# Kernel optimization log

Hardware: AMD Instinct MI355X
Metric: run time of the kernel (lower is better)

The kernel has to match this reference:

```python
"""Hybrid decoder layer (Hymba-style parallel head groups) with DeepNorm post-normalisation.

Per layer i (post-norm, alpha = (2*DEPTH)**0.25):
  h <- LN_a(alpha*h + 0.5*SwiGLU_1(h))                 macaron half-step FFN
  u  = h @ W_in                                         single combined projection, columns split by head group
  att = MoBA block-sparse causal attention (16 heads) with shared T5 relative-position bias
  rw  = RWKV-7 time mixing (16 heads, 64x64 matrix state per head)
  h <- LN_b(alpha*h + concat(att, rw) @ W_out)
  h <- LN_c(alpha*h + 0.5*SwiGLU_2(h))                 macaron half-step FFN
  h <- LN_d(alpha*h + sigmoid(h @ W_g + b_g) * (p[i] @ W_p))   per-layer input embedding

Inputs: x (BATCH, SEQ, D_MODEL), p (DEPTH, BATCH, SEQ, 256), per-layer parameters stacked on a
leading DEPTH axis, one relative-bias table (32, 16) shared by all layers.
Output: (BATCH, SEQ, D_MODEL).
"""
import math
import jax
import jax.numpy as jnp
from jax import lax

D_MODEL = 2048
BATCH = 2
SEQ = 4096
DEPTH = 1

HEAD_DIM = 64
ATT_HEADS = 16
RWKV_HEADS = 16
ATT_WIDTH = ATT_HEADS * HEAD_DIM
RWKV_WIDTH = RWKV_HEADS * HEAD_DIM
MIX_WIDTH = ATT_WIDTH + RWKV_WIDTH
MOBA_BLOCK = 256
MOBA_TOPK = 3
Q_CHUNK = 128
REL_BUCKETS = 32
REL_MAX_DIST = 128
DECAY_LORA = 64
AAA_LORA = 64
GATE_LORA = 160
RWKV_COLS = 3 * RWKV_WIDTH + DECAY_LORA + AAA_LORA + GATE_LORA
IN_COLS = 3 * ATT_WIDTH + RWKV_COLS
D_FF = 5632
PLE_DIM = 256
LN_EPS = 1e-5
GN_EPS = 64e-5
NEG = -1e30
DEEPNORM_ALPHA = (2 * DEPTH) ** 0.25
DEEPNORM_BETA = (8 * DEPTH) ** -0.25


def layer_norm(x, g, b):
    xf = x.astype(jnp.float32)
    mu = xf.mean(-1, keepdims=True)
    var = jnp.square(xf - mu).mean(-1, keepdims=True)
    return (xf - mu) * lax.rsqrt(var + LN_EPS) * g + b


def swiglu(x, w_gate, w_up, w_down):
    return (jax.nn.silu(x @ w_gate) * (x @ w_up)) @ w_down


def rel_bucket(dist):
    max_exact = REL_BUCKETS // 2
    n = jnp.maximum(dist, 0)
    nf = jnp.maximum(n, 1).astype(jnp.float32)
    large = max_exact + (jnp.log(nf / max_exact) / math.log(REL_MAX_DIST / max_exact)
                         * (REL_BUCKETS - max_exact)).astype(jnp.int32)
    large = jnp.minimum(large, REL_BUCKETS - 1)
    return jnp.where(n < max_exact, n, large)


def moba_attention(q, k, v, rel_bias):
    B, H, S, Dh = q.shape
    nb = -(-S // MOBA_BLOCK)
    pad = nb * MOBA_BLOCK - S
    kp = jnp.pad(k, ((0, 0), (0, 0), (0, pad), (0, 0)))
    vp = jnp.pad(v, ((0, 0), (0, 0), (0, pad), (0, 0)))
    k_blk = kp.reshape(B, H, nb, MOBA_BLOCK, Dh)
    v_blk = vp.reshape(B, H, nb, MOBA_BLOCK, Dh)
    k_mean = k_blk.mean(axis=3)
    topk = min(MOBA_TOPK, nb)
    bias_hb = rel_bias.T.astype(jnp.float32)
    head_idx = jnp.arange(H)[None, :, None, None, None]
    offs = jnp.arange(MOBA_BLOCK)
    scale = Dh ** -0.5
    gather = jax.vmap(jax.vmap(lambda blocks, idx: blocks[idx]))

    def chunk(c):
        q0 = c * Q_CHUNK
        qc = lax.dynamic_slice_in_dim(q, q0, Q_CHUNK, axis=2)
        q_pos = q0 + jnp.arange(Q_CHUNK)
        own = q0 // MOBA_BLOCK
        gate = jnp.einsum('bhqd,bhnd->bhqn', qc, k_mean)
        gate = jnp.where(jnp.arange(nb) < own, gate, -jnp.inf)
        _, sel = lax.top_k(gate, topk)
        sel_ok = jnp.arange(topk) < own
        ks = gather(k_blk, sel)
        vs = gather(v_blk, sel)
        s_sel = jnp.einsum('bhqd,bhqnld->bhqnl', qc, ks) * scale
        k_pos_sel = sel[..., None] * MOBA_BLOCK + offs
        b_sel = bias_hb[head_idx, rel_bucket(q_pos[None, None, :, None, None] - k_pos_sel)]
        s_sel = jnp.where(sel_ok[:, None], s_sel + b_sel, NEG)
        k_own = lax.dynamic_slice_in_dim(kp, own * MOBA_BLOCK, MOBA_BLOCK, axis=2)
        v_own = lax.dynamic_slice_in_dim(vp, own * MOBA_BLOCK, MOBA_BLOCK, axis=2)
        dist_own = q_pos[:, None] - (own * MOBA_BLOCK + offs)[None, :]
        s_own = jnp.einsum('bhqd,bhld->bhql', qc, k_own) * scale
        s_own = jnp.where(dist_own >= 0, s_own + bias_hb[:, rel_bucket(dist_own)], NEG)
        n_sel = topk * MOBA_BLOCK
        logits = jnp.concatenate([s_sel.reshape(B, H, Q_CHUNK, n_sel), s_own], axis=-1)
        probs = jax.nn.softmax(logits, axis=-1)
        p_sel = probs[..., :n_sel].reshape(B, H, Q_CHUNK, topk, MOBA_BLOCK)
        p_own = probs[..., n_sel:]
        return (jnp.einsum('bhqnl,bhqnld->bhqd', p_sel, vs)
                + jnp.einsum('bhql,bhld->bhqd', p_own, v_own))

    outs = lax.map(chunk, jnp.arange(S // Q_CHUNK))
    return outs.transpose(1, 2, 0, 3, 4).reshape(B, H, S, Dh)


def rwkv7_time_mix(u, shift_mix, w0, w2, a0, a2, g2, k_k, k_a, r_k, gn_g, gn_b):
    u = u.astype(jnp.float32)
    B, S, _ = u.shape
    H, N, C = RWKV_HEADS, HEAD_DIM, RWKV_WIDTH
    prev = jnp.pad(u, ((0, 0), (1, 0), (0, 0)))[:, :-1]
    u = u + (prev - u) * shift_mix
    r = u[..., 0:C]
    k = u[..., C:2 * C]
    v = u[..., 2 * C:3 * C]
    wd = u[..., 3 * C:3 * C + DECAY_LORA]
    ad = u[..., 3 * C + DECAY_LORA:3 * C + DECAY_LORA + AAA_LORA]
    gd = u[..., 3 * C + DECAY_LORA + AAA_LORA:]
    w_log = -jax.nn.softplus(-(w0 + jnp.tanh(wd) @ w2)) - 0.5
    decay = jnp.exp(-jnp.exp(w_log))
    a = jax.nn.sigmoid(a0 + ad @ a2)
    g = jax.nn.sigmoid(gd) @ g2
    kk = (k * k_k).reshape(B, S, H, N)
    kk = kk / jnp.maximum(jnp.linalg.norm(kk, axis=-1, keepdims=True), 1e-12)
    k = k * (1.0 + (a - 1.0) * k_a)
    hd = lambda t: t.reshape(B, S, H, N)
    r_h, k_h, v_h, w_h, a_h = hd(r), hd(k), hd(v), hd(decay), hd(a)

    def step(state, inp):
        r_t, w_t, k_t, v_t, aa_t, bb_t = inp
        sa = jnp.einsum('bhij,bhj->bhi', state, aa_t)
        state = (state * w_t[:, :, None, :] + sa[..., None] * bb_t[:, :, None, :]
                 + v_t[..., None] * k_t[:, :, None, :])
        return state, jnp.einsum('bhij,bhj->bhi', state, r_t)

    xs = tuple(t.transpose(1, 0, 2, 3) for t in (r_h, w_h, k_h, v_h, -kk, kk * a_h))
    _, ys = lax.scan(step, jnp.zeros((B, H, N, N), jnp.float32), xs)
    y = ys.transpose(1, 0, 2, 3)
    mu = y.mean(-1, keepdims=True)
    var = jnp.square(y - mu).mean(-1, keepdims=True)
    y = ((y - mu) * lax.rsqrt(var + GN_EPS)).reshape(B, S, C) * gn_g + gn_b
    bonus = (r_h * k_h * r_k).sum(-1, keepdims=True) * v_h
    return (y + bonus.reshape(B, S, C)) * g


def setup_inputs(seed: int = 0) -> dict:
    key = jax.random.key(seed)
    ks = iter(jax.random.split(key, 40))
    nrm = lambda shape, s: jax.random.normal(next(ks), shape, jnp.float32) * s
    gain = lambda shape: 1.0 + nrm(shape, 0.02)
    L = DEPTH
    col_scale = jnp.concatenate([
        jnp.ones((2 * ATT_WIDTH,), jnp.float32),
        jnp.full((ATT_WIDTH,), DEEPNORM_BETA, jnp.float32),
        jnp.ones((2 * RWKV_WIDTH,), jnp.float32),
        jnp.full((RWKV_WIDTH,), DEEPNORM_BETA, jnp.float32),
        jnp.ones((DECAY_LORA + AAA_LORA + GATE_LORA,), jnp.float32)])
    return {
        "x": nrm((BATCH, SEQ, D_MODEL), 1.0),
        "p": nrm((DEPTH, BATCH, SEQ, PLE_DIM), 1.0),
        "ffn1_w_gate": nrm((L, D_MODEL, D_FF), D_MODEL ** -0.5),
        "ffn1_w_up": nrm((L, D_MODEL, D_FF), D_MODEL ** -0.5),
        "ffn1_w_down": nrm((L, D_FF, D_MODEL), DEEPNORM_BETA * D_FF ** -0.5),
        "ln1_g": gain((L, D_MODEL)),
        "ln1_b": nrm((L, D_MODEL), 0.02),
        "w_in": nrm((L, D_MODEL, IN_COLS), D_MODEL ** -0.5) * col_scale,
        "rel_bias": nrm((REL_BUCKETS, ATT_HEADS), 0.5),
        "shift_mix": jax.random.uniform(next(ks), (L, RWKV_COLS), jnp.float32),
        "decay_w0": jax.random.uniform(next(ks), (L, RWKV_WIDTH), jnp.float32, -6.0, 1.0),
        "decay_w2": nrm((L, DECAY_LORA, RWKV_WIDTH), 0.5 * DECAY_LORA ** -0.5),
        "a_a0": nrm((L, RWKV_WIDTH), 0.1),
        "a_a2": nrm((L, AAA_LORA, RWKV_WIDTH), 0.5 * AAA_LORA ** -0.5),
        "gate_g2": nrm((L, GATE_LORA, RWKV_WIDTH), GATE_LORA ** -0.5),
        "k_k": 0.85 + nrm((L, RWKV_WIDTH), 0.05),
        "k_a": 1.0 + nrm((L, RWKV_WIDTH), 0.05),
        "r_k": nrm((L, RWKV_HEADS, HEAD_DIM), 0.1),
        "gn_g": gain((L, RWKV_WIDTH)),
        "gn_b": nrm((L, RWKV_WIDTH), 0.02),
        "w_out": nrm((L, MIX_WIDTH, D_MODEL), DEEPNORM_BETA * MIX_WIDTH ** -0.5),
        "ln2_g": gain((L, D_MODEL)),
        "ln2_b": nrm((L, D_MODEL), 0.02),
        "ffn2_w_gate": nrm((L, D_MODEL, D_FF), D_MODEL ** -0.5),
        "ffn2_w_up": nrm((L, D_MODEL, D_FF), D_MODEL ** -0.5),
        "ffn2_w_down": nrm((L, D_FF, D_MODEL), DEEPNORM_BETA * D_FF ** -0.5),
        "ln3_g": gain((L, D_MODEL)),
        "ln3_b": nrm((L, D_MODEL), 0.02),
        "ple_w_up": nrm((L, PLE_DIM, D_MODEL), DEEPNORM_BETA * PLE_DIM ** -0.5),
        "ple_w_gate": nrm((L, D_MODEL, D_MODEL), D_MODEL ** -0.5),
        "ple_b_gate": nrm((L, D_MODEL), 0.02),
        "ln4_g": gain((L, D_MODEL)),
        "ln4_b": nrm((L, D_MODEL), 0.02),
    }


def reference(x, p, ffn1_w_gate, ffn1_w_up, ffn1_w_down, ln1_g, ln1_b, w_in, rel_bias,
              shift_mix, decay_w0, decay_w2, a_a0, a_a2, gate_g2, k_k, k_a, r_k, gn_g, gn_b,
              w_out, ln2_g, ln2_b, ffn2_w_gate, ffn2_w_up, ffn2_w_down, ln3_g, ln3_b,
              ple_w_up, ple_w_gate, ple_b_gate, ln4_g, ln4_b):
    B, S, _ = x.shape
    h = x.astype(jnp.float32)
    alpha = DEEPNORM_ALPHA
    for i in range(DEPTH):
        h = layer_norm(alpha * h + 0.5 * swiglu(h, ffn1_w_gate[i], ffn1_w_up[i], ffn1_w_down[i]),
                       ln1_g[i], ln1_b[i])
        u = (h @ w_in[i]).astype(jnp.float32)
        heads = lambda t: t.reshape(B, S, ATT_HEADS, HEAD_DIM).transpose(0, 2, 1, 3)
        q = heads(u[..., 0:ATT_WIDTH])
        k = heads(u[..., ATT_WIDTH:2 * ATT_WIDTH])
        v = heads(u[..., 2 * ATT_WIDTH:3 * ATT_WIDTH])
        att = moba_attention(q, k, v, rel_bias)
        att = att.transpose(0, 2, 1, 3).reshape(B, S, ATT_WIDTH)
        rw = rwkv7_time_mix(u[..., 3 * ATT_WIDTH:], shift_mix[i], decay_w0[i], decay_w2[i],
                            a_a0[i], a_a2[i], gate_g2[i], k_k[i], k_a[i], r_k[i], gn_g[i], gn_b[i])
        mix = jnp.concatenate([att, rw], axis=-1) @ w_out[i]
        h = layer_norm(alpha * h + mix, ln2_g[i], ln2_b[i])
        h = layer_norm(alpha * h + 0.5 * swiglu(h, ffn2_w_gate[i], ffn2_w_up[i], ffn2_w_down[i]),
                       ln3_g[i], ln3_b[i])
        e = p[i].astype(jnp.float32) @ ple_w_up[i]
        gate = jax.nn.sigmoid(h @ ple_w_gate[i] + ple_b_gate[i])
        h = layer_norm(alpha * h + gate * e, ln4_g[i], ln4_b[i])
    return h.astype(x.dtype)
```

## Files before the change

### kernel.hip

```cpp
#include <hip/hip_runtime.h>
#include <cstdio>
#include <cstdint>
namespace pg8 {
#define PG8_LAS __attribute__((address_space(3)))
typedef unsigned short bf16_t;
typedef short bf16x8 __attribute__((ext_vector_type(8)));
typedef float f32x4 __attribute__((ext_vector_type(4)));
typedef unsigned u32x4 __attribute__((ext_vector_type(4)));
constexpr int BM = 256, BK = 64, HALF = 128, HTB = HALF * BK * 2  , STAGE_BYTES = 8 * HTB, NXCD = 8, WGM = 8;

__host__ __device__ __forceinline__ int lds_byte(int r, int c) { const int st = (r >> 4) * 2 + (c >> 5), rr = r & 15, cc = c & 31, ob = rr * 64 + cc * 2; return st * 1024 + (ob ^ (((ob >> 9) & 1) << 5)); }
__host__ __device__ __forceinline__ void stage_rc(int b, int& R, int& C) { const int st = b / 1024, sb = b % 1024, swz = sb ^ (((sb >> 9) & 1) << 5); R = (st >> 1) * 16 + swz / 64; C = (st & 1) * 32 + (swz % 64) / 2; }
__host__ __device__ __forceinline__ int perm32(int rho) { const int n = rho >> 4, i = rho & 15; return 8 * (i >> 2) + 4 * n + (i & 3); }

struct Unit { int pm, pn; };
struct Gemm { const bf16_t* A; const bf16_t* Bt; int M, N, K; };

struct StaticOrder {
    int nM, nN, nwg, G, c;
    __host__ __device__ void init(int M, int N, int G_, int c_) { nM = M / BM; nN = N / BM; nwg = nM * nN; G = G_; c = c_; }
    __host__ __device__ bool next(int i, Unit& u) const {
        const long L = (long)i * G + c; if (L >= nwg) return false;
        int wgid = (int)L; { const int q = nwg / NXCD, r = nwg % NXCD, xcd = wgid % NXCD, off = wgid / NXCD; wgid = (xcd < r ? xcd * (q + 1) : r * (q + 1) + (xcd - r) * q) + off; }
        const int nig = WGM * nN, gid = wgid / nig, fm = gid * WGM, gsz = (nM - fm) < WGM ? (nM - fm) : WGM;
// ... 346 lines not shown
constexpr int BATCH = 2, SEQ = 4096, DM = 2048, M = BATCH * SEQ;
constexpr int DFF = 5632, NGU = 2 * DFF;
constexpr int INC = 6432, INP = 6656;
constexpr int AW = 1024, RW = 1024, NH = 16, HD = 64;
constexpr int PLE = 256;
constexpr int UQ = 0, UK = 1024, UV = 2048, UR = 3072;
constexpr float LN_EPS = 1e-5f, GN_EPS = 64e-5f;
constexpr float ALPHA = 1.189207115002721f;
constexpr float LOG2E = 1.4426950408889634f;

constexpr size_t MiB = 1u << 20;
constexpr size_t WS_CTL = 0, CTL_ZERO_BYTES = 1 * MiB;
constexpr size_t WS_WGU = 2 * MiB;
constexpr size_t WS_WD = 46 * MiB;
constexpr size_t WS_WIN = 68 * MiB;
constexpr size_t WS_WOUT = 94 * MiB;
constexpr size_t WS_WPG = 102 * MiB;
constexpr size_t WS_WPU = 110 * MiB;
constexpr size_t WS_SMALL = 111 * MiB;
constexpr size_t WS_XB = 112 * MiB;
constexpr size_t WS_BIG = 144 * MiB;
constexpr size_t WS_MIX = 248 * MiB;
constexpr size_t WS_SCAN = 280 * MiB;
constexpr size_t WS_PB = 392 * MiB;
constexpr size_t WS_END = 396 * MiB;
constexpr size_t SM_W2T = 0, SM_A2T = 131072, SM_G2T = 262144, SM_KMEAN = 655360;
constexpr size_t WS_BONUS = 1 * MiB;
static_assert(SM_G2T + 1024 * 192 * 2 <= SM_KMEAN && SM_KMEAN + 2 * 16 * 16 * 64 * 2 <= MiB, "small map");
constexpr int CW_TMO = 0, CW_BAR = 4096, CW_QUEUE = 8192;
constexpr size_t WS_STATS = 65536, WS_CVEC = 262144, WS_GB = 425984;
static_assert(WS_STATS + 3 * 2 * (size_t)M * 4 <= WS_CVEC && WS_CVEC + 2 * (size_t)(INP + NGU + DM) * 4 <= CTL_ZERO_BYTES, "control region map");

constexpr int RING_BYTES = 131072;
constexpr int LDSCTL_OFF = RING_BYTES, MISC_OFF = LDSCTL_OFF + 320;
constexpr int LDS_BYTES = 147456;

#define GAS __attribute__((address_space(1)))
#define LAS __attribute__((address_space(3)))
typedef unsigned short bf16;
typedef unsigned v4u __attribute__((ext_vector_type(4)));
typedef unsigned v2u __attribute__((ext_vector_type(2)));
typedef float f32x4 __attribute__((ext_vector_type(4)));
typedef float f32x16 __attribute__((ext_vector_type(16)));
typedef short bf16x8 __attribute__((ext_vector_type(8)));
typedef short s16x4 __attribute__((ext_vector_type(4)));
typedef GAS unsigned gu32;
// ... 96 lines not shown
    LDS_WAIT(); asm volatile("" ::: "memory");
    const int c = lane & 7;
    float gg[8], bb[8];
    if (LNF) { const f32x4 g0 = *(const GAS f32x4*)(gk + k0 + 8 * c), g1 = *(const GAS f32x4*)(gk + k0 + 8 * c + 4), b0 = *(const GAS f32x4*)(bk + k0 + 8 * c), b1 = *(const GAS f32x4*)(bk + k0 + 8 * c + 4);
#pragma unroll
        for (int i = 0; i < 4; ++i) { gg[i] = g0[i]; gg[4 + i] = g1[i]; bb[i] = b0[i]; bb[4 + i] = b1[i]; } }
#pragma unroll
    for (int j = 0; j < 4; ++j) { const int n = (lane >> 3) + 8 * j; const LAS float* s = scr + (8 * c) * 33 + n;
        float w[8];
#pragma unroll
        for (int i = 0; i < 8; ++i) w[i] = s[i * 33];
        float s1 = 0.f, s2 = 0.f;
        if (LNF) {
#pragma unroll
            for (int i = 0; i < 8; ++i) { s2 += bb[i] * w[i]; w[i] *= gg[i]; } }
        v4u o; o.x = pk2(w[0], w[1]); o.y = pk2(w[2], w[3]); o.z = pk2(w[4], w[5]); o.w = pk2(w[6], w[7]);
        *(GAS v4u*)(WT + (size_t)(orow0 + n) * ldo + k0 + 8 * c) = o;
        if (LNF) { s1 = (bflo(o.x) + bfhi(o.x)) + (bflo(o.y) + bfhi(o.y)) + (bflo(o.z) + bfhi(o.z)) + (bflo(o.w) + bfhi(o.w));
            s1 += __shfl_xor(s1, 1); s2 += __shfl_xor(s2, 1); s1 += __shfl_xor(s1, 2); s2 += __shfl_xor(s2, 2); s1 += __shfl_xor(s1, 4); s2 += __shfl_xor(s2, 4);
            if (c == 0) { atomicAdd(c1 + orow0 + n, s1); atomicAdd(c2 + orow0 + n, s2); } } }
    LDS_WAIT(); asm volatile("" ::: "memory");
}
template <bool LNF = false>
__device__ __forceinline__ void transpose_job(Frame& F, const float* W, int Kvalid, int Kpad, int N, bf16* WT, int ldo, int mode, int& base, const float* gk = nullptr, const float* bk = nullptr, float* c1 = nullptr, float* c2 = nullptr) {
    LAS float* scr = (LAS float*)(F.lds + F.wave * 16384);
    const int gw = F.bid * NWAVES + F.wave, NGW = F.G * NWAVES;
    const int nblk = N / 32, items = (Kpad / 64) * nblk;
    const int first = (gw - base % NGW + NGW) % NGW;
#define TR_DECODE(it, k0_, n0_, orow_) const int k0_ = 64 * ((it) / nblk), n0_ = 32 * ((it) % nblk), orow_ = (mode == 0) ? n0_ : ((n0_ >> 7) * 256 + (mode == 2 ? 128 : 0) + (n0_ & 127))
    TrItem A, B;
    int it = first;
    if (it < items) { TR_DECODE(it, k0, n0, orow); (void)orow; tr_load(A, W, Kvalid, N, k0, n0, F.lane); }
    while (it < items) {
        { const int nx = it + NGW; if (nx < items) { TR_DECODE(nx, k1, n1, orow1); (void)orow1; tr_load(B, W, Kvalid, N, k1, n1, F.lane); }
          TR_DECODE(it, k0, n0, orow); (void)n0; tr_store<LNF>(A, WT, ldo, orow, scr, k0, F.lane, gk, bk, c1, c2); it = nx; }
        if (it >= items) break;
        { const int nx = it + NGW; if (nx < items) { TR_DECODE(nx, k1, n1, orow1); (void)orow1; tr_load(A, W, Kvalid, N, k1, n1, F.lane); }
          TR_DECODE(it, k0, n0, orow); (void)n0; tr_store<LNF>(B, WT, ldo, orow, scr, k0, F.lane, gk, bk, c1, c2); it = nx; }
    }
#undef TR_DECODE
    base += items;
}
__device__ __forceinline__ void convert_bf16(Frame& F, const float* src, bf16* dst, size_t n) {
    const size_t gt = (size_t)F.bid * NT + F.tid, NGT = (size_t)F.G * NT, n8 = n / 8;
    for (size_t i = gt; i < n8; i += 4 * NGT) { f32x4 a[4], b[4];
#pragma unroll
        for (int u = 0; u < 4; ++u) if (i + u * NGT < n8) { a[u] = *(const GAS f32x4*)(src + (i + u * NGT) * 8); b[u] = *(const GAS f32x4*)(src + (i + u * NGT) * 8 + 4); }
#pragma unroll
        for (int u = 0; u < 4; ++u) if (i + u * NGT < n8) { v4u o; o.x = pk2(a[u][0], a[u][1]); o.y = pk2(a[u][2], a[u][3]); o.z = pk2(b[u][0], b[u][1]); o.w = pk2(b[u][2], b[u][3]); *(GAS v4u*)(dst + (i + u * NGT) * 8) = o; } }
}
template <bool LNF>
__device__ __forceinline__ void ffn_weights(Frame& F, int gi, int ui, int di, int& base, const float* gk = nullptr, const float* bk = nullptr, float* c1 = nullptr, float* c2 = nullptr) {
    transpose_job<LNF>(F, F.in[gi], DM, DM, DFF, (bf16*)(F.ws + WS_WGU), DM, 1, base, gk, bk, c1, c2);
    transpose_job<LNF>(F, F.in[ui], DM, DM, DFF, (bf16*)(F.ws + WS_WGU), DM, 2, base, gk, bk, c1, c2);
    transpose_job<false>(F, F.in[di], DFF, DFF, DM, (bf16*)(F.ws + WS_WD), DFF, 0, base);
}

template <bool WRITE_BF16>
__device__ __forceinline__ void ln_phase(Frame& F, float* hz, const float* g, const float* b, bf16* hb) {
    const int gw = F.bid * NWAVES + F.wave, NGW = F.G * NWAVES;
    f32x4 gv[8], bv[8];
#pragma unroll
    for (int j = 0; j < 8; ++j) { gv[j] = *(const GAS f32x4*)(g + F.lane * 4 + 256 * j); bv[j] = *(const GAS f32x4*)(b + F.lane * 4 + 256 * j); }
    for (int m = gw; m < M; m += NGW) {
        GAS f32x4* xr = (GAS f32x4*)(hz + (size_t)m * DM) + F.lane;
        f32x4 v[8]; float s = 0.f;
#pragma unroll
        for (int j = 0; j < 8; ++j) { v[j] = xr[64 * j]; s += (v[j][0] + v[j][1]) + (v[j][2] + v[j][3]); }
        const float mean = wave_sum(s) * (1.f / DM); float s2 = 0.f;
#pragma unroll
        for (int j = 0; j < 8; ++j) { v[j] = v[j] - mean; s2 += (v[j][0] * v[j][0] + v[j][1] * v[j][1]) + (v[j][2] * v[j][2] + v[j][3] * v[j][3]); }
        const float rstd = 1.f / sqrtf(wave_sum(s2) * (1.f / DM) + LN_EPS);
#pragma unroll
        for (int j = 0; j < 8; ++j) { v[j] = v[j] * rstd * gv[j] + bv[j]; xr[64 * j] = v[j]; }
        if (WRITE_BF16) { GAS v2u* o8 = (GAS v2u*)(hb + (size_t)m * DM) + F.lane;
#pragma unroll
            for (int j = 0; j < 8; ++j) { v2u w; w.x = pk2(v[j][0], v[j][1]); w.y = pk2(v[j][2], v[j][3]); o8[64 * j] = w; } }
    }
// ... 354 lines not shown
#pragma unroll
                for (int r = 0; r < 16; ++r) acc[r] += bf2f(*(const LAS bf16*)(L + C_KP * CMB + (32 * tr + crow(r, hi)) * CP + (32 * tc + r32) * 2));
                tile_store_lds(L + C_Q0 * CMB, 32 * tr, 32 * tc, acc, lane);
            } else if (p == 2) {
#pragma unroll
                for (int g = 0; g < 4; ++g) { const v2u rw_ = *(const LAS v2u*)(L + C_RT * CMB + (32 * tc + r32) * CP + (32 * tr + 8 * g + 4 * hi) * 2);
                    acc[4 * g] += bflo(rw_.x); acc[4 * g + 1] += bfhi(rw_.x); acc[4 * g + 2] += bflo(rw_.y); acc[4 * g + 3] += bfhi(rw_.y); }
                tile_store_glb_t(CH + CH_PT / 2, 32 * tr, 32 * tc, acc, lane);
            } else {
#pragma unroll
                for (int r = 0; r < 16; ++r) acc[r] += bf2f(*(const LAS bf16*)(L + C_KR * CMB + (32 * tr + crow(r, hi)) * CP + (32 * tc + r32) * 2));
                tile_store_lds(L + C_Q1 * CMB, 32 * tr, 32 * tc, acc, lane);
            } }
        LBAR();
    }
_Pragma("unroll 1") for (int rep_ = 0; rep_ < DUP_S5; ++rep_)
    {
        const int tr = (w >> 1) & 1, tc = w & 1; f32x16 acc = {};
        acc = tile_mm<true, true>(L + C_VV * CMB, 32 * tr, L + ((w < 4) ? C_Q0 : C_Q1) * CMB, 32 * tc, acc, lane);
        tile_store_glb_t(CH + ((w < 4) ? CH_HT : CH_YV) / 2, 32 * tr, 32 * tc, acc, lane);
        LBAR();
    }
}
__device__ __forceinline__ void chunk_scan(Frame& F, int bh) {
    const int b = bh >> 4, h = bh & 15;
    LAS unsigned char* L = F.lds;
    float* Y = (float*)(F.ws + WS_XB);
    const int lane = F.lane, w = F.wave, r32 = lane & 31, hi = lane >> 5;
    const int tr = (w >> 1) & 1, tc = w & 1; const bool isS = w < 4;
    for (int i = F.tid; i < 2 * CMB / 4; i += NT) ((LAS unsigned*)L)[i] = 0u;
    const bf16* CHb = (const bf16*)(F.ws + WS_WGU + (size_t)(bh * 64) * CH_UNIT);
    const bf16* Bsrc = CHb + (isS ? CH_TT : CH_PT) / 2 + (size_t)(32 * tc + r32) * 64 + 8 * hi;
    const bf16* Csrc = CHb + (isS ? CH_HT : CH_YV) / 2 + (size_t)(32 * tc + r32) * 64 + 32 * tr + 4 * hi;
    bf16x8 bf0[4], bf1[4], bf2[4], bf3[4]; v2u ci0[4], ci1[4], ci2[4], ci3[4];
#define CS_LOAD(BF, CI, cc) do { _Pragma("unroll") for (int ks = 0; ks < 4; ++ks) BF[ks] = *(const GAS bf16x8*)(Bsrc + (size_t)(cc) * (CH_UNIT / 2) + 16 * ks); \
        _Pragma("unroll") for (int g = 0; g < 4; ++g) CI[g] = *(const GAS v2u*)(Csrc + (size_t)(cc) * (CH_UNIT / 2) + 8 * g); } while (0)
#define CS_STEP(BF, CI, c) do { \
        const LAS unsigned char* Sc = L + ((c) & 1) * CMB; LAS unsigned char* Sn = L + (((c) & 1) ^ 1) * CMB; \
        f32x16 acc; \
        _Pragma("unroll") for (int g = 0; g < 4; ++g) { acc[4 * g] = bflo(CI[g].x); acc[4 * g + 1] = bfhi(CI[g].x); acc[4 * g + 2] = bflo(CI[g].y); acc[4 * g + 3] = bfhi(CI[g].y); } \
        _Pragma("unroll") for (int ks = 0; ks < 4; ++ks) acc = __builtin_amdgcn_mfma_f32_32x32x16_bf16(trfrag(Sc, 16 * ks, 32 * tr, lane), BF[ks], acc, 0, 0, 0); \
        if ((c) + 4 < 64) CS_LOAD(BF, CI, (c) + 4); \
        if (isS) { \
            _Pragma("unroll") for (int g = 0; g < 4; ++g) { v2u o; o.x = pk2(acc[4 * g], acc[4 * g + 1]); o.y = pk2(acc[4 * g + 2], acc[4 * g + 3]); \
                *(LAS v2u*)(Sn + (32 * tc + r32) * CP + (32 * tr + 8 * g + 4 * hi) * 2) = o; } \
        } else { \
            float* yp = Y + ((size_t)b * SEQ + (size_t)(c) * 64 + 32 * tc + r32) * RW + h * HD + 32 * tr + 4 * hi; \
            _Pragma("unroll") for (int g = 0; g < 4; ++g) *(GAS f32x4*)(yp + 8 * g) = (f32x4){acc[4 * g], acc[4 * g + 1], acc[4 * g + 2], acc[4 * g + 3]}; \
        } \
        asm volatile("s_waitcnt lgkmcnt(0)" ::: "memory"); __builtin_amdgcn_s_barrier(); asm volatile("" ::: "memory"); } while (0)
    CS_LOAD(bf0, ci0, 0); CS_LOAD(bf1, ci1, 1); CS_LOAD(bf2, ci2, 2); CS_LOAD(bf3, ci3, 3);
    __syncthreads();
#pragma unroll 1
    for (int c = 0; c < 64; c += 4) { CS_STEP(bf0, ci0, c); CS_STEP(bf1, ci1, c + 1); CS_STEP(bf2, ci2, c + 2); CS_STEP(bf3, ci3, c + 3); }
    __syncthreads();
#undef CS_STEP
#undef CS_LOAD
}
__device__ __forceinline__ void rw_finalize(Frame& F) {
    const int gw = F.bid * NWAVES + F.wave, NGW = F.G * NWAVES;
    const float* Y = (const float*)(F.ws + WS_XB); const bf16* VGb = (const bf16*)(F.ws + WS_SCAN);
    const float* bonus = (const float*)(F.ws + WS_BONUS); bf16* mix = (bf16*)(F.ws + WS_MIX);
    const float *gn_g = F.in[18], *gn_b = F.in[19];
    for (int m = gw; m < M; m += NGW) { const int b = m / SEQ, ts = m % SEQ;
        for (int h = 0; h < NH; ++h) { const int c = h * HD + F.lane; const size_t o = (size_t)m * RW + c;
            const bf16* vg = VGb + ((size_t)((b * NH + h) * 64 + (ts >> 6)) * VG_UNIT) / 2 + (ts & 63) * 64 + F.lane;
            const float y = Y[o]; const float mu = wave_sum(y) * (1.f / HD); const float d = y - mu; const float var = wave_sum(d * d) * (1.f / HD);
            const float yn = d * (1.f / sqrtf(var + GN_EPS)) * gn_g[c] + gn_b[c];
            const float val = (yn + bonus[(size_t)m * NH + h] * bf2f(vg[VG_VS / 2])) * bf2f(vg[VG_GG / 2]);
            mix[(size_t)m * DM + AW + c] = (bf16)f2bf(val); }
    }
}

constexpr int AT_K = 0, AT_V = 16384, AT_WS = 32768, AT_GATE = 34816, AT_TAB = 51200, AT_OST = 52224, AT_BYTES = AT_OST + 8 * 4096;
__device__ __forceinline__ int rel_bucket_i(int d) {
    if (d < 16) return d;
    return 16 + (d >= 19) + (d >= 21) + (d >= 24) + (d >= 27) + (d >= 31) + (d >= 35) + (d >= 40) + (d >= 46) + (d >= 52) + (d >= 59) + (d >= 67) + (d >= 77) + (d >= 87) + (d >= 99) + (d >= 113);
}

__device__ __forceinline__ void attn_unit(Frame& F, int b, int h, int qb) {
// ... 115 lines not shown

__device__ __forceinline__ void attn_queue(Frame& F, unsigned* head) {
    volatile LAS unsigned* slot = (volatile LAS unsigned*)(F.lds + MISC_OFF + 64);
    for (;;) {
        __syncthreads();
        if (F.tid == 0) *slot = __hip_atomic_fetch_add(head, 1u, __ATOMIC_RELAXED, __HIP_MEMORY_SCOPE_AGENT);
        __syncthreads();
        const unsigned u = *slot;
        if (u >= 512u) break;
        const int bh = (int)(u & 31u), qb = 15 - (int)(u >> 5);
        attn_unit(F, bh >> 4, bh & 15, qb);
    }
}

#ifndef REP_PHASE
#define REP_PHASE -1
#endif
#ifndef REP_EXTRA
#define REP_EXTRA 1
#endif
#ifndef MK_PER_PHASE
#define MK_PER_PHASE 0
#endif
constexpr int NPHASE = 12;
__global__ void __launch_bounds__(NT, 2) hymba_fwd(Args args) {
    extern __shared__ __attribute__((aligned(16))) unsigned char lds[];
    Frame F;
    F.lds = (LAS unsigned char*)lds;
    F.tid = threadIdx.x; F.lane = F.tid & 63; F.wave = __builtin_amdgcn_readfirstlane(F.tid >> 6);
    F.G = gridDim.x; F.bid = blockIdx.x; F.in = args.in; F.hz = args.out; F.ws = args.ws;
    volatile LAS unsigned* MISC = (volatile LAS unsigned*)(F.lds + MISC_OFF);
    for (int u = F.tid; u < (LDS_BYTES - LDSCTL_OFF) / 4; u += NT) ((LAS unsigned*)(F.lds + LDSCTL_OFF))[u] = 0u;
    __syncthreads();
    gu32* ctl = (gu32*)(F.ws + WS_CTL);
    XcdBarrier bar; bar.bar = (unsigned*)(ctl + CW_BAR); bar.x = 0; bar.st = nullptr;
    if (!MK_PER_PHASE) bar = xcd_barrier_post((unsigned*)(ctl + CW_BAR), MISC + 8);
    const int lo = args.ph_lo, hi = args.ph_hi;
#define IN(k) (lo <= (k) && (k) < hi)
#define SEAM(k) do { if (IN(k) && IN((k) + 1)) xcd_barrier(bar); } while (0)
    bf16* const Wgu = (bf16*)(F.ws + WS_WGU); bf16* const Wd = (bf16*)(F.ws + WS_WD); bf16* const Win = (bf16*)(F.ws + WS_WIN); bf16* const Wout = (bf16*)(F.ws + WS_WOUT);
    bf16* const Wpg = (bf16*)(F.ws + WS_WPG); bf16* const Wpu = (bf16*)(F.ws + WS_WPU);
    bf16* const XB = (bf16*)(F.ws + WS_XB); bf16* const BIG = (bf16*)(F.ws + WS_BIG); bf16* const MIX = (bf16*)(F.ws + WS_MIX); bf16* const EB = (bf16*)(F.ws + WS_SCAN); bf16* const PB = (bf16*)(F.ws + WS_PB);

    float* const stats1 = (float*)(F.ws + WS_STATS); float* const stats2 = stats1 + 2 * M; float* const stats3 = stats2 + 2 * M;
    float* const gb1 = (float*)(F.ws + WS_GB); float* const gb2 = gb1 + 2 * DM;
    float* const c1_in = (float*)(F.ws + WS_CVEC); float* const c2_in = c1_in + INP; float* const c1_gu = c2_in + INP; float* const c2_gu = c1_gu + NGU; float* const c1_pg = c2_gu + NGU; float* const c2_pg = c1_pg + DM;
    if (IN(0)) {
        int base = 0;
        ffn_weights<false>(F, 2, 3, 4, base);
        transpose_job<true>(F, F.in[7], DM, DM, INC, Win, DM, 0, base, F.in[5], F.in[6], c1_in, c2_in);
        transpose_job<false>(F, F.in[20], DM, DM, DM, Wout, DM, 0, base);
        transpose_job<true>(F, F.in[29], DM, DM, DM, Wpg, DM, 0, base, F.in[26], F.in[27], c1_pg, c2_pg);
        transpose_job<false>(F, F.in[28], PLE, PLE, DM, Wpu, PLE, 0, base);
        transpose_job<false>(F, F.in[11], 64, 64, RW, (bf16*)(F.ws + WS_SMALL + SM_W2T), 64, 0, base);
        transpose_job<false>(F, F.in[13], 64, 64, RW, (bf16*)(F.ws + WS_SMALL + SM_A2T), 64, 0, base);
        transpose_job<false>(F, F.in[14], 160, 192, RW, (bf16*)(F.ws + WS_SMALL + SM_G2T), 192, 0, base);
        convert_bf16(F, F.in[0], XB, (size_t)M * DM);
        convert_bf16(F, F.in[1], PB, (size_t)M * PLE);
        if (F.bid == 0) for (int i = F.tid; i < DM; i += NT) { gb1[i] = F.in[5][i]; gb1[DM + i] = F.in[6][i]; gb2[i] = F.in[21][i]; gb2[DM + i] = F.in[22][i]; }
    }
    SEAM(0);
    if (IN(1)) { pg8::Gemm g{XB, Wgu, M, NGU, DM}; pg8::StaticOrder S; S.init(M, NGU, F.G, F.bid); pg8::EpiSwiGLU E{BIG, DFF};
        pg8::gemm_phase<pg8::EpiSwiGLU, pg8::StaticOrder, true, true>(F.lds, g, S, E); }
    SEAM(1);
    if (IN(2)) { pg8::Gemm g{BIG, Wd, M, DM, DFF}; pg8::StaticOrder S; S.init(M, DM, F.G, F.bid);
        pg8::EpiResidLN<false> E{F.in[0], F.hz, XB, DM, ALPHA, 0.5f, pg8::RowStats{nullptr, 0.f, 0.f}, nullptr, nullptr, stats1};
        pg8::gemm_phase<pg8::EpiResidLN<false>, pg8::StaticOrder, true, true>(F.lds, g, S, E); }
    SEAM(2);
    if (IN(3)) { pg8::Gemm g{XB, Win, M, INP, DM}; pg8::StaticOrder S; S.init(M, INP, F.G, F.bid); pg8::EpiBf16LN E{BIG, INP, pg8::RowStats{stats1, 1.f / DM, LN_EPS}, c1_in, c2_in};
        pg8::gemm_phase<pg8::EpiBf16LN, pg8::StaticOrder, true, true>(F.lds, g, S, E); }
    SEAM(3);
#ifndef DUP4
#define DUP4 1
#endif
    if (IN(4)) { kmean_tasks(F); __syncthreads();
#pragma unroll 1
        for (int rep_ = 0; rep_ < DUP4; ++rep_) for (int u = F.bid; u < BATCH * NH * 64; u += F.G) chunk_prepass(F, u); }
    SEAM(4);
    if (IN(5)) {
        for (int t = F.bid; t < BATCH * NH; t += F.G) chunk_scan(F, t);
        attn_queue(F, (unsigned*)(ctl + CW_QUEUE));
    }
    SEAM(5);
    if (IN(6)) { rw_finalize(F); int base = 0; ffn_weights<true>(F, 23, 24, 25, base, F.in[21], F.in[22], c1_gu, c2_gu); }
    SEAM(6);
    if (IN(7)) { { pg8::Gemm g{MIX, Wout, M, DM, DM}; pg8::StaticOrder S; S.init(M, DM, F.G, F.bid);
          pg8::EpiResidLNip E{F.hz, XB, stats1, gb1, DM, M, ALPHA, 1.0f, 1.f / DM, LN_EPS};
          pg8::gemm_phase<pg8::EpiResidLNip, pg8::StaticOrder, true, true>(F.lds, g, S, E); }
        { pg8::Gemm g{PB, Wpu, M, DM, PLE}; pg8::StaticOrder S; S.init(M, DM, F.G, F.bid); pg8::EpiBf16<0> E{EB, DM, nullptr, 0, 0, 1.f};
          pg8::gemm_phase<pg8::EpiBf16<0>, pg8::StaticOrder, true, true>(F.lds, g, S, E); } }
    SEAM(7);
    if (IN(8)) { pg8::Gemm g{XB, Wgu, M, NGU, DM}; pg8::StaticOrder S; S.init(M, NGU, F.G, F.bid); pg8::EpiSwiGLULN E{BIG, DFF, pg8::RowStats{stats2, 1.f / DM, LN_EPS}, c1_gu, c2_gu};
        pg8::gemm_phase<pg8::EpiSwiGLULN, pg8::StaticOrder, true, true>(F.lds, g, S, E); }
    SEAM(8);
    if (IN(9)) { pg8::Gemm g{BIG, Wd, M, DM, DFF}; pg8::StaticOrder S; S.init(M, DM, F.G, F.bid);
        pg8::EpiResidLNip E{F.hz, XB, stats2, gb2, DM, M, ALPHA, 0.5f, 1.f / DM, LN_EPS};
        pg8::gemm_phase<pg8::EpiResidLNip, pg8::StaticOrder, true, true>(F.lds, g, S, E); }
    SEAM(9);
    if (IN(10)) { pg8::Gemm g{XB, Wpg, M, DM, DM}; pg8::StaticOrder S; S.init(M, DM, F.G, F.bid);
        pg8::EpiPleLN E{F.hz, F.hz, EB, F.in[30], DM, ALPHA, pg8::RowStats{stats3, 1.f / DM, LN_EPS}, F.in[26], F.in[27], c1_pg, c2_pg};
        pg8::gemm_phase<pg8::EpiPleLN, pg8::StaticOrder, true, true>(F.lds, g, S, E); }
    SEAM(10);
    if (IN(11)) {
        if (!MK_PER_PHASE && xb_ld((unsigned*)(ctl + CW_BAR) + XB_TMO) != 0u) {
            const float q = __builtin_nanf(""); for (size_t i = (size_t)F.bid * NT + F.tid; i < (size_t)M * DM; i += (size_t)F.G * NT) F.hz[i] = q;
        } else ln_phase<false>(F, F.hz, F.in[31], F.in[32], nullptr);
    }
#undef IN
#undef SEAM
}

extern "C" void kernel_launch(void* const* d_in, const int* in_sizes, int n_in, void* d_out, int out_size, void* d_ws, size_t ws_size, hipStream_t stream) {
    static int grid = 0;
    if (grid == 0) {
        if (n_in != 33 || out_size != M * DM || ws_size < WS_END) { fprintf(stderr, "kernel_launch: unexpected problem (n_in %d out %d ws %zu, need %zu); nothing launched\n", n_in, out_size, ws_size, (size_t)WS_END); grid = -1; return; }
        int dev = 0, cus = 0;
        if (hipGetDevice(&dev) != hipSuccess || hipDeviceGetAttribute(&cus, hipDeviceAttributeMultiprocessorCount, dev) != hipSuccess) { grid = -1; return; }
        if (hipFuncSetAttribute((const void*)hymba_fwd, hipFuncAttributeMaxDynamicSharedMemorySize, LDS_BYTES) != hipSuccess) { fprintf(stderr, "kernel_launch: hipFuncSetAttribute failed\n"); grid = -1; return; }
        grid = cus > 0 ? cus : 256;
        fprintf(stderr, "kernel_launch: grid %d, ws %zu\n", grid, ws_size);
    }
    if (grid < 0) return;
    (void)hipMemsetAsync((char*)d_ws + WS_CTL, 0, CTL_ZERO_BYTES, stream);
    Args a{};
    for (int i = 0; i < 33; ++i) a.in[i] = (const float*)d_in[i];
    a.out = (float*)d_out; a.ws = (unsigned char*)d_ws;
// ... 10 lines not shown
```

Measured before the change: 1.989 ms.

## Overlap FFN2 weight transpose with FFN1 GEMM tail and fuse RWKV finalize into scan

Moves the second FFN's weight transpose into phase 1, using workgroups left idle by the last wave of FFN1 gate/up GEMM tiles, and writes it to a separate workspace region. The chunk scan now stages its inputs through LDS with double buffering and applies the group norm, bonus and gate epilogue inline, writing bf16 output straight into the mix buffer. This removes the separate rw_finalize phase and one grid barrier. In exchange it uses extra workspace and may unbalance phase 1 when the GEMM tile count divides evenly across workgroups.

```diff
diff --git a/kernel.hip b/kernel.hip
--- a/kernel.hip
+++ b/kernel.hip
@@ -392,6 +392,7 @@
 constexpr size_t WS_BIG = 144 * MiB;
 constexpr size_t WS_MIX = 248 * MiB;
 constexpr size_t WS_SCAN = 280 * MiB;
+constexpr size_t WS_F2 = 312 * MiB;
 constexpr size_t WS_PB = 392 * MiB;
 constexpr size_t WS_END = 396 * MiB;
 constexpr size_t SM_W2T = 0, SM_A2T = 131072, SM_G2T = 262144, SM_KMEAN = 655360;
@@ -534,9 +535,9 @@
     LDS_WAIT(); asm volatile("" ::: "memory");
 }
 template <bool LNF = false>
-__device__ __forceinline__ void transpose_job(Frame& F, const float* W, int Kvalid, int Kpad, int N, bf16* WT, int ldo, int mode, int& base, const float* gk = nullptr, const float* bk = nullptr, float* c1 = nullptr, float* c2 = nullptr) {
+__device__ __forceinline__ void transpose_job(Frame& F, const float* W, int Kvalid, int Kpad, int N, bf16* WT, int ldo, int mode, int& base, const float* gk = nullptr, const float* bk = nullptr, float* c1 = nullptr, float* c2 = nullptr, int wrank = -1, int wcount = 0) {
     LAS float* scr = (LAS float*)(F.lds + F.wave * 16384);
-    const int gw = F.bid * NWAVES + F.wave, NGW = F.G * NWAVES;
+    const int gw = (wrank >= 0) ? wrank : F.bid * NWAVES + F.wave, NGW = (wrank >= 0) ? wcount : F.G * NWAVES;
     const int nblk = N / 32, items = (Kpad / 64) * nblk;
     const int first = (gw - base % NGW + NGW) % NGW;
 #define TR_DECODE(it, k0_, n0_, orow_) const int k0_ = 64 * ((it) / nblk), n0_ = 32 * ((it) % nblk), orow_ = (mode == 0) ? n0_ : ((n0_ >> 7) * 256 + (mode == 2 ? 128 : 0) + (n0_ & 127))
@@ -562,10 +563,10 @@
         for (int u = 0; u < 4; ++u) if (i + u * NGT < n8) { v4u o; o.x = pk2(a[u][0], a[u][1]); o.y = pk2(a[u][2], a[u][3]); o.z = pk2(b[u][0], b[u][1]); o.w = pk2(b[u][2], b[u][3]); *(GAS v4u*)(dst + (i + u * NGT) * 8) = o; } }
 }
 template <bool LNF>
-__device__ __forceinline__ void ffn_weights(Frame& F, int gi, int ui, int di, int& base, const float* gk = nullptr, const float* bk = nullptr, float* c1 = nullptr, float* c2 = nullptr) {
-    transpose_job<LNF>(F, F.in[gi], DM, DM, DFF, (bf16*)(F.ws + WS_WGU), DM, 1, base, gk, bk, c1, c2);
-    transpose_job<LNF>(F, F.in[ui], DM, DM, DFF, (bf16*)(F.ws + WS_WGU), DM, 2, base, gk, bk, c1, c2);
-    transpose_job<false>(F, F.in[di], DFF, DFF, DM, (bf16*)(F.ws + WS_WD), DFF, 0, base);
+__device__ __forceinline__ void ffn_weights(Frame& F, int gi, int ui, int di, bf16* Wgu_dst, bf16* Wd_dst, int& base, const float* gk = nullptr, const float* bk = nullptr, float* c1 = nullptr, float* c2 = nullptr, int wrank = -1, int wcount = 0) {
+    transpose_job<LNF>(F, F.in[gi], DM, DM, DFF, Wgu_dst, DM, 1, base, gk, bk, c1, c2, wrank, wcount);
+    transpose_job<LNF>(F, F.in[ui], DM, DM, DFF, Wgu_dst, DM, 2, base, gk, bk, c1, c2, wrank, wcount);
+    transpose_job<false>(F, F.in[di], DFF, DFF, DM, Wd_dst, DFF, 0, base, nullptr, nullptr, nullptr, nullptr, wrank, wcount);
 }
 
 template <bool WRITE_BF16>
@@ -966,40 +967,74 @@
         LBAR();
     }
 }
+constexpr int CS_DATA = 2 * CMB, CS_DSZ = 6 * CMB, CS_GPART = CS_DATA + 2 * CS_DSZ;
+static_assert(CS_GPART + 2048 <= RING_BYTES, "chunk scan LDS");
 __device__ __forceinline__ void chunk_scan(Frame& F, int bh) {
     const int b = bh >> 4, h = bh & 15;
     LAS unsigned char* L = F.lds;
-    float* Y = (float*)(F.ws + WS_XB);
+    bf16* mix = (bf16*)(F.ws + WS_MIX);
     const int lane = F.lane, w = F.wave, r32 = lane & 31, hi = lane >> 5;
     const int tr = (w >> 1) & 1, tc = w & 1; const bool isS = w < 4;
     for (int i = F.tid; i < 2 * CMB / 4; i += NT) ((LAS unsigned*)L)[i] = 0u;
-    const bf16* CHb = (const bf16*)(F.ws + WS_WGU + (size_t)(bh * 64) * CH_UNIT);
-    const bf16* Bsrc = CHb + (isS ? CH_TT : CH_PT) / 2 + (size_t)(32 * tc + r32) * 64 + 8 * hi;
-    const bf16* Csrc = CHb + (isS ? CH_HT : CH_YV) / 2 + (size_t)(32 * tc + r32) * 64 + 32 * tr + 4 * hi;
-    bf16x8 bf0[4], bf1[4], bf2[4], bf3[4]; v2u ci0[4], ci1[4], ci2[4], ci3[4];
-#define CS_LOAD(BF, CI, cc) do { _Pragma("unroll") for (int ks = 0; ks < 4; ++ks) BF[ks] = *(const GAS bf16x8*)(Bsrc + (size_t)(cc) * (CH_UNIT / 2) + 16 * ks); \
-        _Pragma("unroll") for (int g = 0; g < 4; ++g) CI[g] = *(const GAS v2u*)(Csrc + (size_t)(cc) * (CH_UNIT / 2) + 8 * g); } while (0)
-#define CS_STEP(BF, CI, c) do { \
-        const LAS unsigned char* Sc = L + ((c) & 1) * CMB; LAS unsigned char* Sn = L + (((c) & 1) ^ 1) * CMB; \
-        f32x16 acc; \
-        _Pragma("unroll") for (int g = 0; g < 4; ++g) { acc[4 * g] = bflo(CI[g].x); acc[4 * g + 1] = bfhi(CI[g].x); acc[4 * g + 2] = bflo(CI[g].y); acc[4 * g + 3] = bfhi(CI[g].y); } \
-        _Pragma("unroll") for (int ks = 0; ks < 4; ++ks) acc = __builtin_amdgcn_mfma_f32_32x32x16_bf16(trfrag(Sc, 16 * ks, 32 * tr, lane), BF[ks], acc, 0, 0, 0); \
-        if ((c) + 4 < 64) CS_LOAD(BF, CI, (c) + 4); \
-        if (isS) { \
-            _Pragma("unroll") for (int g = 0; g < 4; ++g) { v2u o; o.x = pk2(acc[4 * g], acc[4 * g + 1]); o.y = pk2(acc[4 * g + 2], acc[4 * g + 3]); \
-                *(LAS v2u*)(Sn + (32 * tc + r32) * CP + (32 * tr + 8 * g + 4 * hi) * 2) = o; } \
-        } else { \
-            float* yp = Y + ((size_t)b * SEQ + (size_t)(c) * 64 + 32 * tc + r32) * RW + h * HD + 32 * tr + 4 * hi; \
-            _Pragma("unroll") for (int g = 0; g < 4; ++g) *(GAS f32x4*)(yp + 8 * g) = (f32x4){acc[4 * g], acc[4 * g + 1], acc[4 * g + 2], acc[4 * g + 3]}; \
-        } \
-        asm volatile("s_waitcnt lgkmcnt(0)" ::: "memory"); __builtin_amdgcn_s_barrier(); asm volatile("" ::: "memory"); } while (0)
-    CS_LOAD(bf0, ci0, 0); CS_LOAD(bf1, ci1, 1); CS_LOAD(bf2, ci2, 2); CS_LOAD(bf3, ci3, 3);
+    LAS float* gpart = (LAS float*)(L + CS_GPART);
+    const unsigned char* CHb = F.ws + WS_WGU + (size_t)(bh * 64) * CH_UNIT + (size_t)(F.tid >> 3) * 128 + (F.tid & 7) * 16;
+    const unsigned char* VGb = F.ws + WS_SCAN + (size_t)(bh * 64) * VG_UNIT + (size_t)(F.tid >> 3) * 128 + (F.tid & 7) * 16;
+    const int ldst = (F.tid >> 3) * CP + (F.tid & 7) * 16;
+    const float* bonus = (const float*)(F.ws + WS_BONUS) + ((size_t)b * SEQ + 32 * tc + r32) * NH + h;
+    f32x4 gng[4], gnb[4];
+#pragma unroll
+    for (int g = 0; g < 4; ++g) { gng[g] = *(const GAS f32x4*)(F.in[18] + h * HD + 32 * tr + 8 * g + 4 * hi); gnb[g] = *(const GAS f32x4*)(F.in[19] + h * HD + 32 * tr + 8 * g + 4 * hi); }
+    v4u pre[6];
+#define CS_LOAD(cc) do { _Pragma("unroll") for (int k = 0; k < 4; ++k) pre[k] = *(const GAS v4u*)(CHb + (size_t)(cc) * CH_UNIT + k * 8192); \
+        pre[4] = *(const GAS v4u*)(VGb + (size_t)(cc) * VG_UNIT); pre[5] = *(const GAS v4u*)(VGb + (size_t)(cc) * VG_UNIT + 8192); } while (0)
+#define CS_WRITE(buf) do { _Pragma("unroll") for (int k = 0; k < 6; ++k) *(LAS v4u*)(L + CS_DATA + (buf) * CS_DSZ + k * CMB + ldst) = pre[k]; } while (0)
+    CS_LOAD(0); CS_WRITE(0); CS_LOAD(1);
     __syncthreads();
 #pragma unroll 1
-    for (int c = 0; c < 64; c += 4) { CS_STEP(bf0, ci0, c); CS_STEP(bf1, ci1, c + 1); CS_STEP(bf2, ci2, c + 2); CS_STEP(bf3, ci3, c + 3); }
+    for (int c = 0; c < 64; ++c) {
+        const LAS unsigned char* Sc = L + (c & 1) * CMB; LAS unsigned char* Sn = L + ((c & 1) ^ 1) * CMB;
+        const LAS unsigned char* D = L + CS_DATA + (c & 1) * CS_DSZ;
+        if (c + 1 < 64) CS_WRITE((c + 1) & 1);
+        if (c + 2 < 64) CS_LOAD(c + 2);
+        const float bon = isS ? 0.f : bonus[(size_t)c * 64 * NH];
+        const LAS unsigned char* Bm = D + (isS ? 0 : 1) * CMB + (32 * tc + r32) * CP + 8 * hi * 2;
+        const LAS unsigned char* Cm = D + (isS ? 2 : 3) * CMB + (32 * tc + r32) * CP + (32 * tr + 4 * hi) * 2;
+        f32x16 acc;
+#pragma unroll
+        for (int g = 0; g < 4; ++g) { const v2u ci = *(const LAS v2u*)(Cm + 16 * g); acc[4 * g] = bflo(ci.x); acc[4 * g + 1] = bfhi(ci.x); acc[4 * g + 2] = bflo(ci.y); acc[4 * g + 3] = bfhi(ci.y); }
+#pragma unroll
+        for (int ks = 0; ks < 4; ++ks) acc = __builtin_amdgcn_mfma_f32_32x32x16_bf16(trfrag(Sc, 16 * ks, 32 * tr, lane), *(const LAS bf16x8*)(Bm + 32 * ks), acc, 0, 0, 0);
+        LAS float* gp = gpart + (c & 1) * 256;
+        v2u vv[4], gg[4];
+        if (isS) {
+#pragma unroll
+            for (int g = 0; g < 4; ++g) { v2u o; o.x = pk2(acc[4 * g], acc[4 * g + 1]); o.y = pk2(acc[4 * g + 2], acc[4 * g + 3]);
+                *(LAS v2u*)(Sn + (32 * tc + r32) * CP + (32 * tr + 8 * g + 4 * hi) * 2) = o; }
+        } else {
+            float s1 = 0.f, s2 = 0.f;
+#pragma unroll
+            for (int r = 0; r < 16; ++r) { s1 += acc[r]; s2 += acc[r] * acc[r]; }
+            s1 = swapsum(s1); s2 = swapsum(s2);
+            if (hi == 0) { gp[(tr * 2 + tc) * 32 + r32] = s1; gp[128 + (tr * 2 + tc) * 32 + r32] = s2; }
+#pragma unroll
+            for (int g = 0; g < 4; ++g) { vv[g] = *(const LAS v2u*)(D + 4 * CMB + (32 * tc + r32) * CP + (32 * tr + 8 * g + 4 * hi) * 2); gg[g] = *(const LAS v2u*)(D + 5 * CMB + (32 * tc + r32) * CP + (32 * tr + 8 * g + 4 * hi) * 2); }
+        }
+        asm volatile("s_waitcnt lgkmcnt(0)" ::: "memory"); __builtin_amdgcn_s_barrier(); asm volatile("" ::: "memory");
+        if (!isS) {
+            const float t1 = gp[tc * 32 + r32] + gp[(2 + tc) * 32 + r32], t2 = gp[128 + tc * 32 + r32] + gp[128 + (2 + tc) * 32 + r32];
+            const float mu = t1 * (1.f / HD); const float rstd = __builtin_amdgcn_rsqf(fmaxf(t2 * (1.f / HD) - mu * mu, 0.f) + GN_EPS);
+            bf16* mp = mix + ((size_t)b * SEQ + (size_t)c * 64 + 32 * tc + r32) * DM + AW + h * HD + 32 * tr + 4 * hi;
+#pragma unroll
+            for (int g = 0; g < 4; ++g) {
+                const float v0 = bflo(vv[g].x), v1 = bfhi(vv[g].x), v2 = bflo(vv[g].y), v3 = bfhi(vv[g].y), g0 = bflo(gg[g].x), g1 = bfhi(gg[g].x), g2 = bflo(gg[g].y), g3 = bfhi(gg[g].y);
+                const float o0 = ((acc[4 * g] - mu) * rstd * gng[g][0] + gnb[g][0] + bon * v0) * g0, o1 = ((acc[4 * g + 1] - mu) * rstd * gng[g][1] + gnb[g][1] + bon * v1) * g1;
+                const float o2 = ((acc[4 * g + 2] - mu) * rstd * gng[g][2] + gnb[g][2] + bon * v2) * g2, o3 = ((acc[4 * g + 3] - mu) * rstd * gng[g][3] + gnb[g][3] + bon * v3) * g3;
+                v2u o; o.x = cvtpk(o0, o1); o.y = cvtpk(o2, o3); *(GAS v2u*)(mp + 8 * g) = o; }
+        }
+    }
     __syncthreads();
-#undef CS_STEP
 #undef CS_LOAD
+#undef CS_WRITE
 }
 __device__ __forceinline__ void rw_finalize(Frame& F) {
     const int gw = F.bid * NWAVES + F.wave, NGW = F.G * NWAVES;
@@ -1161,7 +1196,7 @@
 #ifndef MK_PER_PHASE
 #define MK_PER_PHASE 0
 #endif
-constexpr int NPHASE = 12;
+constexpr int NPHASE = 11;
 __global__ void __launch_bounds__(NT, 2) hymba_fwd(Args args) {
     extern __shared__ __attribute__((aligned(16))) unsigned char lds[];
     Frame F;
@@ -1178,6 +1213,7 @@
 #define IN(k) (lo <= (k) && (k) < hi)
 #define SEAM(k) do { if (IN(k) && IN((k) + 1)) xcd_barrier(bar); } while (0)
     bf16* const Wgu = (bf16*)(F.ws + WS_WGU); bf16* const Wd = (bf16*)(F.ws + WS_WD); bf16* const Win = (bf16*)(F.ws + WS_WIN); bf16* const Wout = (bf16*)(F.ws + WS_WOUT);
+    bf16* const Wgu2 = (bf16*)(F.ws + WS_F2); bf16* const Wd2 = (bf16*)(F.ws + WS_F2 + 44 * MiB);
     bf16* const Wpg = (bf16*)(F.ws + WS_WPG); bf16* const Wpu = (bf16*)(F.ws + WS_WPU);
     bf16* const XB = (bf16*)(F.ws + WS_XB); bf16* const BIG = (bf16*)(F.ws + WS_BIG); bf16* const MIX = (bf16*)(F.ws + WS_MIX); bf16* const EB = (bf16*)(F.ws + WS_SCAN); bf16* const PB = (bf16*)(F.ws + WS_PB);
 
@@ -1186,7 +1222,7 @@
     float* const c1_in = (float*)(F.ws + WS_CVEC); float* const c2_in = c1_in + INP; float* const c1_gu = c2_in + INP; float* const c2_gu = c1_gu + NGU; float* const c1_pg = c2_gu + NGU; float* const c2_pg = c1_pg + DM;
     if (IN(0)) {
         int base = 0;
-        ffn_weights<false>(F, 2, 3, 4, base);
+        ffn_weights<false>(F, 2, 3, 4, Wgu, Wd, base);
         transpose_job<true>(F, F.in[7], DM, DM, INC, Win, DM, 0, base, F.in[5], F.in[6], c1_in, c2_in);
         transpose_job<false>(F, F.in[20], DM, DM, DM, Wout, DM, 0, base);
         transpose_job<true>(F, F.in[29], DM, DM, DM, Wpg, DM, 0, base, F.in[26], F.in[27], c1_pg, c2_pg);
@@ -1200,7 +1236,10 @@
     }
     SEAM(0);
     if (IN(1)) { pg8::Gemm g{XB, Wgu, M, NGU, DM}; pg8::StaticOrder S; S.init(M, NGU, F.G, F.bid); pg8::EpiSwiGLU E{BIG, DFF};
-        pg8::gemm_phase<pg8::EpiSwiGLU, pg8::StaticOrder, true, true>(F.lds, g, S, E); }
+        pg8::gemm_phase<pg8::EpiSwiGLU, pg8::StaticOrder, true, true>(F.lds, g, S, E);
+        { const int nwg = (M / 256) * (NGU / 256), rem = nwg % F.G; int base = 0;
+          if (rem == 0) ffn_weights<true>(F, 23, 24, 25, Wgu2, Wd2, base, F.in[21], F.in[22], c1_gu, c2_gu);
+          else if (F.bid >= rem) ffn_weights<true>(F, 23, 24, 25, Wgu2, Wd2, base, F.in[21], F.in[22], c1_gu, c2_gu, (F.bid - rem) * NWAVES + F.wave, (F.G - rem) * NWAVES); } }
     SEAM(1);
     if (IN(2)) { pg8::Gemm g{BIG, Wd, M, DM, DFF}; pg8::StaticOrder S; S.init(M, DM, F.G, F.bid);
         pg8::EpiResidLN<false> E{F.in[0], F.hz, XB, DM, ALPHA, 0.5f, pg8::RowStats{nullptr, 0.f, 0.f}, nullptr, nullptr, stats1};
@@ -1221,26 +1260,24 @@
         attn_queue(F, (unsigned*)(ctl + CW_QUEUE));
     }
     SEAM(5);
-    if (IN(6)) { rw_finalize(F); int base = 0; ffn_weights<true>(F, 23, 24, 25, base, F.in[21], F.in[22], c1_gu, c2_gu); }
-    SEAM(6);
-    if (IN(7)) { { pg8::Gemm g{MIX, Wout, M, DM, DM}; pg8::StaticOrder S; S.init(M, DM, F.G, F.bid);
+    if (IN(6)) { { pg8::Gemm g{MIX, Wout, M, DM, DM}; pg8::StaticOrder S; S.init(M, DM, F.G, F.bid);
           pg8::EpiResidLNip E{F.hz, XB, stats1, gb1, DM, M, ALPHA, 1.0f, 1.f / DM, LN_EPS};
           pg8::gemm_phase<pg8::EpiResidLNip, pg8::StaticOrder, true, true>(F.lds, g, S, E); }
         { pg8::Gemm g{PB, Wpu, M, DM, PLE}; pg8::StaticOrder S; S.init(M, DM, F.G, F.bid); pg8::EpiBf16<0> E{EB, DM, nullptr, 0, 0, 1.f};
           pg8::gemm_phase<pg8::EpiBf16<0>, pg8::StaticOrder, true, true>(F.lds, g, S, E); } }
+    SEAM(6);
+    if (IN(7)) { pg8::Gemm g{XB, Wgu2, M, NGU, DM}; pg8::StaticOrder S; S.init(M, NGU, F.G, F.bid); pg8::EpiSwiGLULN E{BIG, DFF, pg8::RowStats{stats2, 1.f / DM, LN_EPS}, c1_gu, c2_gu};
+        pg8::gemm_phase<pg8::EpiSwiGLULN, pg8::StaticOrder, true, true>(F.lds, g, S, E); }
     SEAM(7);
-    if (IN(8)) { pg8::Gemm g{XB, Wgu, M, NGU, DM}; pg8::StaticOrder S; S.init(M, NGU, F.G, F.bid); pg8::EpiSwiGLULN E{BIG, DFF, pg8::RowStats{stats2, 1.f / DM, LN_EPS}, c1_gu, c2_gu};
-        pg8::gemm_phase<pg8::EpiSwiGLULN, pg8::StaticOrder, true, true>(F.lds, g, S, E); }
-    SEAM(8);
-    if (IN(9)) { pg8::Gemm g{BIG, Wd, M, DM, DFF}; pg8::StaticOrder S; S.init(M, DM, F.G, F.bid);
+    if (IN(8)) { pg8::Gemm g{BIG, Wd2, M, DM, DFF}; pg8::StaticOrder S; S.init(M, DM, F.G, F.bid);
         pg8::EpiResidLNip E{F.hz, XB, stats2, gb2, DM, M, ALPHA, 0.5f, 1.f / DM, LN_EPS};
         pg8::gemm_phase<pg8::EpiResidLNip, pg8::StaticOrder, true, true>(F.lds, g, S, E); }
-    SEAM(9);
-    if (IN(10)) { pg8::Gemm g{XB, Wpg, M, DM, DM}; pg8::StaticOrder S; S.init(M, DM, F.G, F.bid);
+    SEAM(8);
+    if (IN(9)) { pg8::Gemm g{XB, Wpg, M, DM, DM}; pg8::StaticOrder S; S.init(M, DM, F.G, F.bid);
         pg8::EpiPleLN E{F.hz, F.hz, EB, F.in[30], DM, ALPHA, pg8::RowStats{stats3, 1.f / DM, LN_EPS}, F.in[26], F.in[27], c1_pg, c2_pg};
         pg8::gemm_phase<pg8::EpiPleLN, pg8::StaticOrder, true, true>(F.lds, g, S, E); }
-    SEAM(10);
-    if (IN(11)) {
+    SEAM(9);
+    if (IN(10)) {
         if (!MK_PER_PHASE && xb_ld((unsigned*)(ctl + CW_BAR) + XB_TMO) != 0u) {
             const float q = __builtin_nanf(""); for (size_t i = (size_t)F.bid * NT + F.tid; i < (size_t)M * DM; i += (size_t)F.G * NT) F.hz[i] = q;
         } else ln_phase<false>(F, F.hz, F.in[31], F.in[32], nullptr);
```

Result: faster. 1.853 ms (-6.8%).
